# Kernel tuning notes

Hardware: AMD Instinct MI355X
Metric: run time of the kernel (lower is better)

The kernel has to match this reference:

```python
"""Hybrid parallel-branch decoder trunk: DEPTH layers of a Griffin-style gated merge of four causal token mixers.

Each layer: h = RMSNorm(x); one combined input projection of h whose columns are partitioned among
(A) a short gated depthwise conv mixer, (B) forgetting attention (FoX) with QK-norm, (C) an HGRN2 gated
linear recurrence with state expansion, (D) a chunked gMLP spatial-gating mixer, their SiLU gate paths,
and the per-branch per-channel merge-gate logits. Each branch output is multiplied by its SiLU gate,
projected to D_MODEL, weighted by sigmoid(merge gate) and summed; one output projection is added to the
residual. Then a Gemma-3n style per-layer input embedding p[i] is projected, gated by a sigmoid of the
normalised residual, and added.

Inputs:  x (BATCH, SEQ, D_MODEL), p (DEPTH, BATCH, SEQ, PLE_DIM), per-layer stacked parameters.
Output:  (BATCH, SEQ, D_MODEL).
"""
import jax, jax.numpy as jnp
from jax import lax
import numpy as np

D_MODEL = 1024
BATCH = 4
SEQ = 8192
DEPTH = 4

PLE_DIM = 256
N_BRANCH = 4
BRANCH_WIDTH = 256
HEAD_DIM = 64
N_HEADS = BRANCH_WIDTH // HEAD_DIM
CONV_WIDTH = 3
ATTN_BLOCK = 128
GLA_CHUNK = 64
SPATIAL_CHUNK = 128
EPS = 1e-6
MASK_VALUE = -1e30
IN_COLS = 15 * BRANCH_WIDTH + N_HEADS + N_BRANCH * D_MODEL


def _split_points():
    W = BRANCH_WIDTH
    sizes = [W] * 4 + [W] * 4 + [N_HEADS] + [W] * 4 + [W] * 3 + [N_BRANCH * D_MODEL]
    return [int(s) for s in np.cumsum(sizes)[:-1]]


def rms_norm(x, g):
    xf = x.astype(jnp.float32)
    return xf * lax.rsqrt(jnp.mean(xf * xf, axis=-1, keepdims=True) + EPS) * g.astype(jnp.float32)


def group_rms_norm(x, g):
    Bn, S, W = x.shape
    xg = x.astype(jnp.float32).reshape(Bn, S, N_HEADS, HEAD_DIM)
    xg = xg * lax.rsqrt(jnp.mean(xg * xg, axis=-1, keepdims=True) + EPS)
    return (xg * g.astype(jnp.float32).reshape(N_HEADS, HEAD_DIM)).reshape(Bn, S, W)


def short_conv_mixer(x_in, b, c, w, bias):
    S = x_in.shape[1]
    z = c.astype(jnp.float32) * x_in.astype(jnp.float32)
    zp = jnp.pad(z, ((0, 0), (CONV_WIDTH - 1, 0), (0, 0)))
    wf = w.astype(jnp.float32)
    y = zp[:, 0:S] * wf[0]
    for tap in range(1, CONV_WIDTH):
        y = y + zp[:, tap:tap + S] * wf[tap]
    return b.astype(jnp.float32) * (y + bias.astype(jnp.float32))


def forgetting_attention(q, k, v, f_logit, gq, gk):
    Bn, S, _ = q.shape
    f32 = jnp.float32

    def heads(t):
        return t.astype(f32).reshape(Bn, S, N_HEADS, HEAD_DIM).transpose(0, 2, 1, 3)

    qh = rms_norm(heads(q), gq)
    kh = rms_norm(heads(k), gk)
    vh = heads(v)
    cum = jnp.cumsum(jax.nn.log_sigmoid(f_logit.astype(f32)).transpose(0, 2, 1), axis=-1)
    nb = S // ATTN_BLOCK
    qb = qh.reshape(Bn, N_HEADS, nb, ATTN_BLOCK, HEAD_DIM).transpose(2, 0, 1, 3, 4)
    cb = cum.reshape(Bn, N_HEADS, nb, ATTN_BLOCK).transpose(2, 0, 1, 3)
    kpos = jnp.arange(S)
    scale = HEAD_DIM ** -0.5

    def block(args):
        qi, ci, bi = args
        logits = jnp.einsum('bhqd,bhkd->bhqk', qi, kh) * scale + (ci[..., None] - cum[:, :, None, :])
        qpos = bi * ATTN_BLOCK + jnp.arange(ATTN_BLOCK)
        mask = qpos[:, None] >= kpos[None, :]
        probs = jax.nn.softmax(jnp.where(mask, logits, MASK_VALUE), axis=-1)
        return jnp.einsum('bhqk,bhkd->bhqd', probs, vh)

    o = lax.map(block, (qb, cb, jnp.arange(nb)))
    return o.transpose(1, 0, 3, 2, 4).reshape(Bn, S, N_HEADS * HEAD_DIM)


def hgrn2_recurrence(q, f_logit, i_in, lb, gain):
    Bn, S, W = q.shape
    f32 = jnp.float32
    qf = jax.nn.silu(q.astype(f32))
    fl = f_logit.astype(f32)
    lbf = lb.astype(f32)
    log_g = jnp.log(lbf + (1.0 - lbf) * jax.nn.sigmoid(fl))
    kf = (1.0 - lbf) * jax.nn.sigmoid(-fl)
    vf = i_in.astype(f32)
    nc = S // GLA_CHUNK

    def chunks(t):
        return t.reshape(Bn, nc, GLA_CHUNK, N_HEADS, HEAD_DIM).transpose(1, 0, 3, 2, 4)

    causal = jnp.tril(jnp.ones((GLA_CHUNK, GLA_CHUNK), dtype=bool))[:, :, None]

    def step(state, inp):
        qc, kc, vc, gc = inp
        b = jnp.cumsum(gc, axis=2)
        o_inter = jnp.einsum('bhtk,bhkv->bhtv', qc * jnp.exp(b), state)
        diff = b[:, :, :, None, :] - b[:, :, None, :, :]
        decay = jnp.where(causal, jnp.exp(jnp.where(causal, diff, 0.0)), 0.0)
        scores = jnp.einsum('bhtk,bhsk,bhtsk->bhts', qc, kc, decay)
        o_intra = jnp.einsum('bhts,bhsv->bhtv', scores, vc)
        b_last = b[:, :, -1]
        new_state = jnp.exp(b_last)[..., None] * state + jnp.einsum(
            'bhsk,bhsv->bhkv', kc * jnp.exp(b_last[:, :, None] - b), vc)
        return new_state, o_inter + o_intra

    state0 = jnp.zeros((Bn, N_HEADS, HEAD_DIM, HEAD_DIM), f32)
    _, o = lax.scan(step, state0, (chunks(qf), chunks(kf), chunks(vf), chunks(log_g)))
    o = o.transpose(1, 0, 3, 2, 4).reshape(Bn, S, W)
    return group_rms_norm(o, gain)


def spatial_gating_mixer(u, v, gv, w_s, b_s):
    Bn, S, W = u.shape
    vn = group_rms_norm(v, gv).reshape(Bn, S // SPATIAL_CHUNK, SPATIAL_CHUNK, N_HEADS, HEAD_DIM)
    causal = jnp.tril(jnp.ones((SPATIAL_CHUNK, SPATIAL_CHUNK), dtype=jnp.float32))
    w = w_s.astype(jnp.float32) * causal
    s = jnp.einsum('gts,bnsgc->bntgc', w, vn) + b_s.astype(jnp.float32).T[None, None, :, :, None]
    return u.astype(jnp.float32) * s.reshape(Bn, S, W)


def setup_inputs(seed: int = 0) -> dict:
    key = jax.random.key(seed)
    ks = jax.random.split(key, 24)
    W = BRANCH_WIDTH
    n = jax.random.normal
    f32 = jnp.float32
    return {
        "x": n(ks[0], (BATCH, SEQ, D_MODEL), f32),
        "p": n(ks[1], (DEPTH, BATCH, SEQ, PLE_DIM), f32),
        "norm_mix": 1.0 + 0.02 * n(ks[2], (DEPTH, D_MODEL), f32),
        "w_in": n(ks[3], (DEPTH, D_MODEL, IN_COLS), f32) * D_MODEL ** -0.5,
        "conv_w": n(ks[4], (DEPTH, CONV_WIDTH, W), f32) * CONV_WIDTH ** -0.5,
        "conv_b": 0.02 * n(ks[5], (DEPTH, W), f32),
        "fgate_bias": jnp.linspace(1.0, 4.0, N_HEADS, dtype=f32) + 0.1 * n(ks[6], (DEPTH, N_HEADS), f32),
        "q_norm": 1.0 + 0.02 * n(ks[7], (DEPTH, HEAD_DIM), f32),
        "k_norm": 1.0 + 0.02 * n(ks[8], (DEPTH, HEAD_DIM), f32),
        "lb_logits": 0.5 * n(ks[9], (DEPTH, W), f32),
        "hgrn_norm": 1.0 + 0.02 * n(ks[10], (DEPTH, W), f32),
        "sgu_norm": 1.0 + 0.02 * n(ks[11], (DEPTH, W), f32),
        "spatial_w": 0.5 * n(ks[12], (DEPTH, N_HEADS, SPATIAL_CHUNK, SPATIAL_CHUNK), f32) * SPATIAL_CHUNK ** -0.5,
        "spatial_b": 1.0 + 0.02 * n(ks[13], (DEPTH, N_HEADS, SPATIAL_CHUNK), f32),
        "w_up": n(ks[14], (DEPTH, N_BRANCH, W, D_MODEL), f32) * W ** -0.5,
        "merge_b": 0.02 * n(ks[15], (DEPTH, N_BRANCH, D_MODEL), f32),
        "w_o": n(ks[16], (DEPTH, D_MODEL, D_MODEL), f32) * (0.5 * D_MODEL ** -0.5),
        "norm_ple": 1.0 + 0.02 * n(ks[17], (DEPTH, D_MODEL), f32),
        "w_ple_gate": n(ks[18], (DEPTH, D_MODEL, D_MODEL), f32) * D_MODEL ** -0.5,
        "w_ple_proj": n(ks[19], (DEPTH, PLE_DIM, D_MODEL), f32) * (0.5 * PLE_DIM ** -0.5),
    }


def reference(x, p, norm_mix, w_in, conv_w, conv_b, fgate_bias, q_norm, k_norm, lb_logits,
              hgrn_norm, sgu_norm, spatial_w, spatial_b, w_up, merge_b, w_o, norm_ple,
              w_ple_gate, w_ple_proj):
    dt = x.dtype
    Bn, S, _ = x.shape
    splits = _split_points()
    lb_p = jax.nn.softmax(lb_logits.astype(jnp.float32), axis=0)
    lower_bounds = jnp.clip(jnp.cumsum(lb_p, axis=0) - lb_p[0], 0.0, 1.0)
    for li in range(DEPTH):
        h = rms_norm(x, norm_mix[li]).astype(dt)
        z = h @ w_in[li]
        (a_x, a_b, a_c, a_g,
         b_q, b_k, b_v, b_g, b_f,
         c_q, c_f, c_i, c_g,
         d_u, d_v, d_g, m_logits) = jnp.split(z, splits, axis=-1)

        y_a = short_conv_mixer(a_x, a_b, a_c, conv_w[li], conv_b[li]).astype(dt) * jax.nn.silu(a_g)
        y_b = forgetting_attention(b_q, b_k, b_v, b_f + fgate_bias[li], q_norm[li], k_norm[li]).astype(dt) * jax.nn.silu(b_g)
        y_c = hgrn2_recurrence(c_q, c_f, c_i, lower_bounds[li], hgrn_norm[li]).astype(dt) * jax.nn.silu(c_g)
        y_d = spatial_gating_mixer(d_u, d_v, sgu_norm[li], spatial_w[li], spatial_b[li]).astype(dt) * jax.nn.silu(d_g)

        branches = (y_a, y_b, y_c, y_d)
        gate_logits = m_logits.reshape(Bn, S, N_BRANCH, D_MODEL)
        merged = jax.nn.sigmoid(gate_logits[:, :, 0] + merge_b[li, 0]) * (branches[0] @ w_up[li, 0])
        for bi in range(1, N_BRANCH):
            merged = merged + jax.nn.sigmoid(gate_logits[:, :, bi] + merge_b[li, bi]) * (branches[bi] @ w_up[li, bi])
        x = x + merged @ w_o[li]

        hp = rms_norm(x, norm_ple[li]).astype(dt)
        x = x + jax.nn.sigmoid(hp @ w_ple_gate[li]) * (p[li] @ w_ple_proj[li])
    return x
```

## Files before the change

### kernel.hip

```cpp
#include <hip/hip_runtime.h>
#include <hip/hip_cooperative_groups.h>
#include <cstdio>
#include <cstdint>
namespace cg = cooperative_groups;

#define LAS __attribute__((address_space(3)))
typedef unsigned short bf16_t;
typedef short bf16x8 __attribute__((ext_vector_type(8)));
typedef float f32x4 __attribute__((ext_vector_type(4)));
typedef float f32x16 __attribute__((ext_vector_type(16)));
typedef unsigned u32x4 __attribute__((ext_vector_type(4)));
typedef unsigned u32x2 __attribute__((ext_vector_type(2)));

constexpr int MTOK = 32768, DM = 1024, SEQ = 8192, NBAT = 4, BW = 256, NH = 4, HD = 64, DEPTH = 4, PLE = 256, INC = 7940;
constexpr int ZLD = 3840;
constexpr int Z_AX = 0, Z_AB = 256, Z_AC = 512, Z_AG = 768, Z_BQ = 1024, Z_BK = 1280, Z_BV = 1536, Z_BG = 1792,
              Z_CQ = 2048, Z_CF = 2304, Z_CI = 2560, Z_CG = 2816, Z_DU = 3072, Z_DV = 3328, Z_DG = 3584;
constexpr float EPS = 1e-6f, LOG2E = 1.4426950408889634f;
constexpr int NTHR = 512, NWAVES = 8;
constexpr int LDS_BYTES = 147456;

constexpr size_t MiB = 1u << 20;
constexpr size_t WS_WIN = 1 * MiB;
constexpr size_t WS_WUP = 17 * MiB;
// ... 274 lines not shown
    static constexpr bool SUBACC = false;
    bf16_t* O;
    __device__ __forceinline__ void operator()(const Acc& acc, const Unit& u, int wr, int wc, int fr, int fq) const {
        const int row0 = u.pm * BM + wr * 64 + fr, col0 = u.pn * BM + wc * 32 + 8 * fq;
#pragma unroll
        for (int ai = 0; ai < 2; ++ai)
#pragma unroll
            for (int m = 0; m < 4; ++m) { bf16_t* rowp = O + (size_t)(row0 + ai * HALF + m * 16) * DM + col0;
#pragma unroll
                for (int bj = 0; bj < 2; ++bj) *(u32x4*)(rowp + bj * HALF) = pack8(acc[ai][bj][m][0], acc[ai][bj][m][1]); }
    }
};
struct EpiPle {
    static constexpr bool SUBACC = false;
    float* x; const bf16_t* PP; const float* partB; bf16_t* xgn; const float* gain; float* partA; int has_next; const unsigned char* ldsr;
    __device__ __forceinline__ void operator()(const Acc& acc, const Unit& u, int wr, int wc, int fr, int fq) const {
        const int row0 = u.pm * BM + wr * 64 + fr, col0 = u.pn * BM + wc * 32 + 8 * fq; float rs[2][4]; row_rstd_lds(partB, ldsr, u.pm, wr, fr, fq, rs);
        f32x4 gv[2][2];
#pragma unroll
        for (int bj = 0; bj < 2; ++bj)
#pragma unroll
            for (int n = 0; n < 2; ++n) gv[bj][n] = has_next ? *(const f32x4*)(gain + col0 + bj * HALF + 4 * n) : (f32x4){0.f, 0.f, 0.f, 0.f};
#pragma unroll
        for (int ai = 0; ai < 2; ++ai)
#pragma unroll
            for (int m = 0; m < 4; ++m) { const size_t r = (size_t)(row0 + ai * HALF + m * 16); float ss = 0.f; const float s = rs[ai][m];
#pragma unroll
                for (int bj = 0; bj < 2; ++bj) { const size_t off = r * DM + col0 + bj * HALF;
                    f32x4 p0, p1; unpack8(*(const u32x4*)(PP + off), p0, p1);
                    f32x4 v0 = *(const f32x4*)(x + off), v1 = *(const f32x4*)(x + off + 4);
#pragma unroll
                    for (int e = 0; e < 4; ++e) { v0[e] += sigm(acc[ai][bj][m][0][e] * s) * p0[e]; v1[e] += sigm(acc[ai][bj][m][1][e] * s) * p1[e]; }
                    *(f32x4*)(x + off) = v0; *(f32x4*)(x + off + 4) = v1;
                    if (has_next) {
                        ss += (v0[0] * v0[0] + v0[1] * v0[1]) + (v0[2] * v0[2] + v0[3] * v0[3]) + (v1[0] * v1[0] + v1[1] * v1[1]) + (v1[2] * v1[2] + v1[3] * v1[3]);
                        *(u32x4*)(xgn + off) = pack8(v0 * gv[bj][0], v1 * gv[bj][1]); } }
                if (has_next) { ss += __shfl_xor(ss, 16); ss += __shfl_xor(ss, 32);
                    if (fq == 0) partA[(size_t)(u.pn * 4 + wc) * MTOK + r] = ss; } }
    }
};
}

struct Args { const float* in[20]; float* out; unsigned char* ws; };
enum { I_X = 0, I_P, I_NMIX, I_WIN, I_CONVW, I_CONVB, I_FGB, I_QN, I_KN, I_LB, I_HGN, I_SGN, I_SPW, I_SPB, I_WUP, I_MB, I_WO, I_NPLE, I_WPG, I_WPP };

__device__ __forceinline__ Args load_args() {
    const volatile __attribute__((address_space(4))) unsigned long long* kp = (const volatile __attribute__((address_space(4))) unsigned long long*)__builtin_amdgcn_kernarg_segment_ptr();
    Args r;
#pragma unroll
    for (int i = 0; i < 20; ++i) r.in[i] = (const float*)kp[i];
    r.out = (float*)kp[20]; r.ws = (unsigned char*)kp[21]; return r;
}
__device__ __forceinline__ void transpose_item(const float* W, int ldw, int K, bf16_t* WT, int drow0, int k0, int srccol, float* scr, int lane) {
    float tv[32];
#pragma unroll
    for (int i = 0; i < 32; ++i) { const int kk = 2 * i + (lane >> 5); tv[i] = (srccol >= 0) ? W[(size_t)(k0 + kk) * ldw + srccol] : 0.f; }
#pragma unroll
    for (int i = 0; i < 32; ++i) { const int kk = 2 * i + (lane >> 5); scr[kk * 33 + (lane & 31)] = tv[i]; }
    asm volatile("s_waitcnt lgkmcnt(0)" ::: "memory");
    const int c = lane & 7;
#pragma unroll
    for (int j = 0; j < 4; ++j) { const int n = (lane >> 3) + 8 * j; const float* s = scr + (8 * c) * 33 + n;
        u32x4 o; o.x = pk2(s[0 * 33], s[1 * 33]); o.y = pk2(s[2 * 33], s[3 * 33]); o.z = pk2(s[4 * 33], s[5 * 33]); o.w = pk2(s[6 * 33], s[7 * 33]);
        *(u32x4*)(WT + (size_t)(drow0 + n) * K + k0 + 8 * c) = o; }
    asm volatile("s_waitcnt lgkmcnt(0)" ::: "memory");
}
__device__ __forceinline__ void convert_win_item(const Args& a, int L, int item, float* scr, int lane) {
    const int kb = item >> 8, db = item & 255, l5 = lane & 31;
    int src;
    if (db < 64) src = 32 * db + l5; else if (db < 120) src = 32 * db + 4 + l5; else if (db == 120) src = (l5 < 4) ? 2048 + l5 : -1; else if (db < 128) src = -1; else src = 3844 + 32 * (db - 128) + l5;
    transpose_item(a.in[I_WIN] + (size_t)L * DM * INC, INC, DM, (bf16_t*)(a.ws + WS_WIN), 32 * db, 64 * kb, src, scr, lane);
}
__device__ __forceinline__ void convert_small_item(const Args& a, int item, float* scr, int lane) {
    const int L = item / 1664; int r = item % 1664; const int l5 = lane & 31;
    if (r < 512) { const int b = r >> 7, q = r & 127, kb = q >> 5, nb = q & 31;
        transpose_item(a.in[I_WUP] + (size_t)(L * 4 + b) * BW * DM, DM, BW, (bf16_t*)(a.ws + WS_WUP) + (size_t)(L * 4 + b) * DM * BW, 32 * nb, 64 * kb, 32 * nb + l5, scr, lane); return; }
    r -= 512;
    if (r < 512) { const int kb = r >> 5, nb = r & 31;
        transpose_item(a.in[I_WO] + (size_t)L * DM * DM, DM, DM, (bf16_t*)(a.ws + WS_WO) + (size_t)L * DM * DM, 32 * nb, 64 * kb, 32 * nb + l5, scr, lane); return; }
    r -= 512;
    if (r < 512) { const int kb = r >> 5, nb = r & 31;
        transpose_item(a.in[I_WPG] + (size_t)L * DM * DM, DM, DM, (bf16_t*)(a.ws + WS_WPG) + (size_t)L * DM * DM, 32 * nb, 64 * kb, 32 * nb + l5, scr, lane); return; }
    r -= 512;
    { const int kb = r >> 5, nb = r & 31;
        transpose_item(a.in[I_WPP] + (size_t)L * PLE * DM, DM, PLE, (bf16_t*)(a.ws + WS_WPP) + (size_t)L * DM * PLE, 32 * nb, 64 * kb, 32 * nb + l5, scr, lane); }
}
__device__ __forceinline__ void convert_p(const Args& a, int L) {
    const float* src = a.in[I_P] + (size_t)L * MTOK * PLE; bf16_t* dst = (bf16_t*)(a.ws + WS_PBF);
    const size_t N = (size_t)MTOK * PLE / 8, stride = (size_t)gridDim.x * NTHR, g0 = (size_t)blockIdx.x * NTHR + opq(threadIdx.x);
    if (N % (4 * stride) == 0) {
        for (size_t i = g0; i < N; i += 4 * stride) { f32x4 v[4][2];
#pragma unroll
            for (int q = 0; q < 4; ++q) { v[q][0] = *(const f32x4*)(src + (i + q * stride) * 8); v[q][1] = *(const f32x4*)(src + (i + q * stride) * 8 + 4); }
#pragma unroll
            for (int q = 0; q < 4; ++q) *(u32x4*)(dst + (i + q * stride) * 8) = pack8(v[q][0], v[q][1]); }
    } else for (size_t i = g0; i < N; i += stride) { const f32x4 v0 = *(const f32x4*)(src + i * 8), v1 = *(const f32x4*)(src + i * 8 + 4); *(u32x4*)(dst + i * 8) = pack8(v0, v1); }
}

__device__ __forceinline__ void conv_item(const bf16_t* Z, bf16_t* Y, const float* cw, const float* cb, int idx) {
    const int t = idx >> 5, c = (idx & 31) * 8, s = t & (SEQ - 1);
    const bf16_t* zr = Z + (size_t)t * ZLD;
    f32x4 acc0 = (f32x4){0.f, 0.f, 0.f, 0.f}, acc1 = acc0;
#pragma unroll
    for (int tap = 0; tap < 3; ++tap) { const int back = (2 - tap) <= s ? (2 - tap) : 0; const float on = (2 - tap) <= s ? 1.f : 0.f;
        f32x4 x0, x1, c0, c1; unpack8(*(const u32x4*)(zr - (size_t)back * ZLD + Z_AX + c), x0, x1); unpack8(*(const u32x4*)(zr - (size_t)back * ZLD + Z_AC + c), c0, c1);
        const f32x4 w0 = *(const f32x4*)(cw + tap * BW + c) * on, w1 = *(const f32x4*)(cw + tap * BW + c + 4) * on;
        acc0 += x0 * c0 * w0; acc1 += x1 * c1 * w1; }
    f32x4 b0, b1, g0, g1; unpack8(*(const u32x4*)(zr + Z_AB + c), b0, b1); unpack8(*(const u32x4*)(zr + Z_AG + c), g0, g1);
    acc0 = b0 * (acc0 + *(const f32x4*)(cb + c)) * silu4(g0); acc1 = b1 * (acc1 + *(const f32x4*)(cb + c + 4)) * silu4(g1);
    *(u32x4*)(Y + (size_t)t * DM + c) = pack8(acc0, acc1);
}
__device__ __forceinline__ void conv_branch(const Args& a, int li) {
    const bf16_t* Z = (const bf16_t*)(a.ws + WS_ZG); bf16_t* Y = (bf16_t*)(a.ws + WS_BUFY);
    const float* cw = a.in[I_CONVW] + (size_t)li * 3 * BW; const float* cb = a.in[I_CONVB] + (size_t)li * BW;
    const int N = MTOK * 32, stride = gridDim.x * NTHR, g0 = blockIdx.x * NTHR + opq(threadIdx.x);
    if (N % (4 * stride) == 0) { for (int base = g0; base < N; base += 4 * stride) {
#pragma unroll
        for (int q = 0; q < 4; ++q) conv_item(Z, Y, cw, cb, base + q * stride); } }
    else for (int idx = g0; idx < N; idx += stride) conv_item(Z, Y, cw, cb, idx);
}
__device__ __forceinline__ void qk_item(bf16_t* Z, const float* gq, const float* gk, int idx) {
    const int t = idx >> 5, h = (idx >> 3) & 3, l8 = idx & 7;
    bf16_t* qp = Z + (size_t)t * ZLD + Z_BQ + 64 * h + 8 * l8; bf16_t* kp = Z + (size_t)t * ZLD + Z_BK + 64 * h + 8 * l8;
    f32x4 q0, q1, k0, k1; unpack8(*(const u32x4*)qp, q0, q1); unpack8(*(const u32x4*)kp, k0, k1);
    float sq = (q0[0] * q0[0] + q0[1] * q0[1]) + (q0[2] * q0[2] + q0[3] * q0[3]) + (q1[0] * q1[0] + q1[1] * q1[1]) + (q1[2] * q1[2] + q1[3] * q1[3]);
    float sk = (k0[0] * k0[0] + k0[1] * k0[1]) + (k0[2] * k0[2] + k0[3] * k0[3]) + (k1[0] * k1[0] + k1[1] * k1[1]) + (k1[2] * k1[2] + k1[3] * k1[3]);
    sq = DPP_ADD(sq, 0xB1); sk = DPP_ADD(sk, 0xB1); sq = DPP_ADD(sq, 0x4E); sk = DPP_ADD(sk, 0x4E);
    sq += __shfl_xor(sq, 4); sk += __shfl_xor(sk, 4);
    const float rq = __builtin_amdgcn_rsqf(sq * (1.0f / HD) + EPS) * (0.125f * LOG2E), rk = __builtin_amdgcn_rsqf(sk * (1.0f / HD) + EPS);
    const f32x4 gq0 = *(const f32x4*)(gq + 8 * l8), gq1 = *(const f32x4*)(gq + 8 * l8 + 4), gk0 = *(const f32x4*)(gk + 8 * l8), gk1 = *(const f32x4*)(gk + 8 * l8 + 4);
    *(u32x4*)qp = pack8(q0 * gq0 * rq, q1 * gq1 * rq); *(u32x4*)kp = pack8(k0 * gk0 * rk, k1 * gk1 * rk);
}
__device__ __forceinline__ void qk_norm(const Args& a, int li) {
    bf16_t* Z = (bf16_t*)(a.ws + WS_ZG); const float* gq = a.in[I_QN] + li * HD; const float* gk = a.in[I_KN] + li * HD;
    const int N = MTOK * 32, stride = gridDim.x * NTHR, g0 = blockIdx.x * NTHR + opq(threadIdx.x);
    if (N % (4 * stride) == 0) { for (int base = g0; base < N; base += 4 * stride) {
#pragma unroll
        for (int q = 0; q < 4; ++q) qk_item(Z, gq, gk, base + q * stride); } }
    else for (int idx = g0; idx < N; idx += stride) qk_item(Z, gq, gk, idx);
}
__device__ __forceinline__ void v_transpose(const Args& a, unsigned char* lds) {
    const bf16_t* Z = (const bf16_t*)(a.ws + WS_ZG); bf16_t* VT = (bf16_t*)(a.ws + WS_VT);
    const int tid = opq(threadIdx.x); const int kv = tid >> 3, dg = tid & 7;
    int u = blockIdx.x, buf = 0;
    u32x4 reg = (u32x4){0u, 0u, 0u, 0u};
    if (u < 2048) { const int bh = u >> 7, tb = u & 127; reg = *(const u32x4*)(Z + (size_t)((bh >> 2) * SEQ + 64 * tb + kv) * ZLD + Z_BV + 64 * (bh & 3) + 8 * dg); }
    for (; u < 2048; u += gridDim.x) {
        bf16_t* tile = (bf16_t*)lds + buf * (64 * 72);
        const int bh = u >> 7, tb = u & 127;
// ... 94 lines not shown
    for (int u = blockIdx.x; u < 1024; u += gridDim.x) {
        const int ci = u >> 2, g = u & 3; const size_t row0 = (size_t)ci * 128;
        const float* gv = a.in[I_SGN] + li * BW + 64 * g;
        if (g != gloaded) { const float* wsrc = a.in[I_SPW] + ((size_t)li * NH + g) * 128 * 128; gloaded = g;
#pragma unroll
            for (int i = 0; i < 4; ++i) { const int e8 = i * NTHR + tid, t = e8 >> 4, s0 = (e8 & 15) * 8;
                f32x4 w0 = *(const f32x4*)(wsrc + t * 128 + s0), w1 = *(const f32x4*)(wsrc + t * 128 + s0 + 4);
#pragma unroll
                for (int j = 0; j < 4; ++j) { if (s0 + j > t) w0[j] = 0.f; if (s0 + 4 + j > t) w1[j] = 0.f; }
                *(u32x4*)(WB + t * 136 + s0) = pack8(w0, w1); } }
#pragma unroll
        for (int pass = 0; pass < 2; ++pass) { const int r = (tid >> 3) + 64 * pass, l8 = tid & 7;
            f32x4 v0, v1; unpack8(*(const u32x4*)(Z + (row0 + r) * ZLD + Z_DV + 64 * g + 8 * l8), v0, v1);
            float ss = (v0[0] * v0[0] + v0[1] * v0[1]) + (v0[2] * v0[2] + v0[3] * v0[3]) + (v1[0] * v1[0] + v1[1] * v1[1]) + (v1[2] * v1[2] + v1[3] * v1[3]);
#pragma unroll
            for (int o = 1; o < 8; o <<= 1) ss += __shfl_xor(ss, o);
            const float rstd = 1.0f / sqrtf(ss * (1.0f / HD) + EPS);
            v0 = v0 * rstd * *(const f32x4*)(gv + 8 * l8); v1 = v1 * rstd * *(const f32x4*)(gv + 8 * l8 + 4);
#pragma unroll
            for (int j = 0; j < 4; ++j) { VT[(8 * l8 + j) * 136 + r] = (bf16_t)f2bf(v0[j]); VT[(8 * l8 + 4 + j) * 136 + r] = (bf16_t)f2bf(v1[j]); } }
        __syncthreads();
        { const int tb = wid >> 1, cb = wid & 1;
          f32x16 acc;
#pragma unroll
          for (int r = 0; r < 16; ++r) acc[r] = 0.f;
          const bf16_t* ap = VT + (32 * cb + r32) * 136 + 8 * hi; const bf16_t* bp = WB + (32 * tb + r32) * 136 + 8 * hi;
          for (int ks = 0; ks < 2 * (tb + 1); ++ks) acc = __builtin_amdgcn_mfma_f32_32x32x16_bf16(*(const bf16x8*)(ap + 16 * ks), *(const bf16x8*)(bp + 16 * ks), acc, 0, 0, 0);
          const int t = 32 * tb + r32; const float bs = a.in[I_SPB][((size_t)li * NH + g) * 128 + t];
#pragma unroll
          for (int rr = 0; rr < 4; ++rr) { const int c0 = 32 * cb + 8 * rr + 4 * hi;
              const bf16_t* zr = Z + (row0 + t) * ZLD + 64 * g + c0; const u32x2 uw = *(const u32x2*)(zr + Z_DU), gw = *(const u32x2*)(zr + Z_DG);
              const float o0 = bflo(uw.x) * (acc[4 * rr + 0] + bs) * silu(bflo(gw.x)), o1 = bfhi(uw.x) * (acc[4 * rr + 1] + bs) * silu(bfhi(gw.x)),
                          o2 = bflo(uw.y) * (acc[4 * rr + 2] + bs) * silu(bflo(gw.y)), o3 = bfhi(uw.y) * (acc[4 * rr + 3] + bs) * silu(bfhi(gw.y));
              *(u32x2*)(Y + (row0 + t) * DM + 768 + 64 * g + c0) = (u32x2){pk2(o0, o1), pk2(o2, o3)}; } }
        __syncthreads();
    }
}
__device__ __forceinline__ void hgrn_scan(const Args& a, int unit) {
    float* U = (float*)(a.ws + WS_U); const float* dvec = (const float*)(a.ws + WS_DVEC);
    const int bh = unit >> 3, e = (unit & 7) * 512 + opq(threadIdx.x), k = e >> 6;
    float st = 0.f;
    for (int c0 = 0; c0 < 128; c0 += 32) { float uv[32], dv[32];
#pragma unroll
        for (int j = 0; j < 32; ++j) { uv[j] = U[((size_t)(bh * 128 + c0 + j)) * 4096 + e]; dv[j] = dvec[(size_t)(bh * 128 + c0 + j) * 64 + k]; }
#pragma unroll
        for (int j = 0; j < 32; ++j) { U[((size_t)(bh * 128 + c0 + j)) * 4096 + e] = st; st = dv[j] * st + uv[j]; } }
}
__device__ __forceinline__ int pi32(int m) { return (m & 19) | ((m >> 1) & 4) | ((m << 1) & 8); }
__device__ __forceinline__ void attn_unit(const Args& a, int li, unsigned char* lds, int b, int h, int qb) {
    const bf16_t* Z = (const bf16_t*)(a.ws + WS_ZG); const bf16_t* VT = (const bf16_t*)(a.ws + WS_VT); bf16_t* Y = (bf16_t*)(a.ws + WS_BUFY);
    const float* cum = (const float*)(a.ws + WS_CUM); const float* btot = (const float*)(a.ws + WS_BTOT);
    unsigned char* Ks = lds; unsigned char* Vs = lds + 18432; float* cks = (float*)(lds + 36864); float* offs = (float*)(lds + 37376); float* tmp = (float*)(lds + 37504);
    float* thrp = (float*)(lds + 37632); int* cntp = (int*)(lds + 37636);
    const int tid = opq(threadIdx.x), lane = tid & 63, wid = tid >> 6, r32 = lane & 31, hi = lane >> 5;
    const size_t rowb = (size_t)b * SEQ; const int t0 = 256 * qb, bh = b * 4 + h;
    if (tid < 32) tmp[tid] = btot[(b * 32 + tid) * 4 + h];
    if (wid == 1) { float mq = fabsf(a.in[I_QN][li * HD + lane]), mk = fabsf(a.in[I_KN][li * HD + lane]);
#pragma unroll
        for (int o = 1; o < 64; o <<= 1) { mq = fmaxf(mq, __shfl_xor(mq, o)); mk = fmaxf(mk, __shfl_xor(mk, o)); }
        if (lane == 0) { *thrp = 32.0f + 2.0f * 1.02f * 8.0f * mq * mk; *cntp = 0; } }
    __syncthreads();
    if (tid == 0) { float run = 0.f; for (int i = 0; i < 32; ++i) { offs[i] = run; run += tmp[i]; } }
    __syncthreads();
    { const float cq0 = offs[qb] + cum[(rowb + t0) * 4 + h];
      if (tid < 4 * qb) { const int tl = 64 * tid + 63; const float cl = offs[tl >> 8] + cum[(rowb + tl) * 4 + h]; if (cq0 - cl < -(*thrp)) atomicAdd(cntp, 1); } }
    __syncthreads();
    const int jstart = *cntp, jend = 4 * qb + 3;
    const int tq = t0 + 32 * wid + r32;
    const float cq2 = (offs[qb] + cum[(rowb + tq) * 4 + h]) * LOG2E;
    bf16x8 qr[4];
#pragma unroll
    for (int d0 = 0; d0 < 4; ++d0) qr[d0] = *(const bf16x8*)(Z + (rowb + tq) * ZLD + Z_BQ + 64 * h + 16 * d0 + 8 * hi);
    f32x16 o0, o1;
#pragma unroll
    for (int r = 0; r < 16; ++r) { o0[r] = 0.f; o1[r] = 0.f; }
    float mrun = -1e30f, lrun = 0.f;
    const int srow = tid >> 3, sc8 = tid & 7;
    const bf16_t* kgp = Z + (rowb + srow) * ZLD + Z_BK + 64 * h + 8 * sc8;
    const bf16_t* vgp = VT + ((size_t)bh * 64 + srow) * SEQ + 8 * sc8;
    const int krow = pi32(r32);
    u32x4 kA = *(const u32x4*)(kgp + (size_t)(64 * jstart) * ZLD), vA = *(const u32x4*)(vgp + 64 * jstart), kB = kA, vB = vA;
    float cA = 0.f, cB = 0.f;
    if (tid < 64) { const int t = 64 * jstart + tid; cA = -(offs[t >> 8] + cum[(rowb + t) * 4 + h]) * LOG2E; }
    if (jstart + 1 <= jend) { kB = *(const u32x4*)(kgp + (size_t)(64 * (jstart + 1)) * ZLD); vB = *(const u32x4*)(vgp + 64 * (jstart + 1));
        if (tid < 64) { const int t = 64 * (jstart + 1) + tid; cB = -(offs[t >> 8] + cum[(rowb + t) * 4 + h]) * LOG2E; } }
#define ATT_STEP(KR, VR, CR, JT, BUF) do { const int jt_ = (JT); \
        unsigned char* Kb = Ks + (BUF) * 9216; unsigned char* Vb = Vs + (BUF) * 9216; float* cb = cks + (BUF) * 64; \
        *(u32x4*)(Kb + srow * 144 + sc8 * 16) = KR; *(u32x4*)(Vb + srow * 144 + sc8 * 16) = VR; if (tid < 64) cb[tid] = CR; \
        __syncthreads(); \
        if (jt_ + 2 <= jend) { KR = *(const u32x4*)(kgp + (size_t)(64 * (jt_ + 2)) * ZLD); VR = *(const u32x4*)(vgp + 64 * (jt_ + 2)); \
            if (tid < 64) { const int t = 64 * (jt_ + 2) + tid; CR = -(offs[t >> 8] + cum[(rowb + t) * 4 + h]) * LOG2E; } } \
        const int tile_lo = 64 * jt_, wq_lo = t0 + 32 * wid; \
        if (tile_lo <= wq_lo + 31) { \
            f32x16 p0, p1; \
            _Pragma("unroll") for (int r = 0; r < 16; ++r) { p0[r] = cq2; p1[r] = cq2; } \
            _Pragma("unroll") for (int d0 = 0; d0 < 4; ++d0) { \
                const bf16x8 k0 = *(const bf16x8*)(Kb + krow * 144 + 32 * d0 + 16 * hi), k1 = *(const bf16x8*)(Kb + (32 + krow) * 144 + 32 * d0 + 16 * hi); \
                p0 = __builtin_amdgcn_mfma_f32_32x32x16_bf16(k0, qr[d0], p0, 0, 0, 0); p1 = __builtin_amdgcn_mfma_f32_32x32x16_bf16(k1, qr[d0], p1, 0, 0, 0); } \
            const bool need_mask = (tile_lo + 63 > wq_lo); \
            float rm = -1e30f; \
            _Pragma("unroll") for (int g = 0; g < 4; ++g) { \
                const int kv0 = 32 * (g >> 1) + 16 * (g & 1) + 8 * hi; const f32x4 c0 = *(const f32x4*)(cb + kv0), c1 = *(const f32x4*)(cb + kv0 + 4); \
                _Pragma("unroll") for (int e = 0; e < 8; ++e) { const float ck = e < 4 ? c0[e & 3] : c1[e & 3]; const int r = (g & 1) * 8 + e; \
                    float s = (g < 2 ? p0[r] : p1[r]) + ck; \
                    if (need_mask && (tile_lo + kv0 + e > tq)) s = -1e30f; \
                    if (g < 2) p0[r] = s; else p1[r] = s; rm = fmaxf(rm, s); } } \
            rm = fmaxf(rm, __shfl_xor(rm, 32)); \
            const float mnew = fmaxf(mrun, rm), alpha = __builtin_amdgcn_exp2f(mrun - mnew); mrun = mnew; \
            float ls = 0.f; \
            _Pragma("unroll") for (int r = 0; r < 16; ++r) { p0[r] = __builtin_amdgcn_exp2f(p0[r] - mnew); p1[r] = __builtin_amdgcn_exp2f(p1[r] - mnew); ls += p0[r] + p1[r]; } \
            lrun = lrun * alpha + ls; \
            _Pragma("unroll") for (int r = 0; r < 16; ++r) { o0[r] *= alpha; o1[r] *= alpha; } \
            bf16x8 pa[4]; \
            _Pragma("unroll") for (int j = 0; j < 4; ++j) { u32x4 w; \
                if (j < 2) { w.x = pk2(p0[8 * (j & 1) + 0], p0[8 * (j & 1) + 1]); w.y = pk2(p0[8 * (j & 1) + 2], p0[8 * (j & 1) + 3]); w.z = pk2(p0[8 * (j & 1) + 4], p0[8 * (j & 1) + 5]); w.w = pk2(p0[8 * (j & 1) + 6], p0[8 * (j & 1) + 7]); } \
                else { w.x = pk2(p1[8 * (j & 1) + 0], p1[8 * (j & 1) + 1]); w.y = pk2(p1[8 * (j & 1) + 2], p1[8 * (j & 1) + 3]); w.z = pk2(p1[8 * (j & 1) + 4], p1[8 * (j & 1) + 5]); w.w = pk2(p1[8 * (j & 1) + 6], p1[8 * (j & 1) + 7]); } \
                pa[j] = __builtin_bit_cast(bf16x8, w); } \
            _Pragma("unroll") for (int j = 0; j < 4; ++j) { \
                const bf16x8 v0 = *(const bf16x8*)(Vb + r32 * 144 + (16 * j + 8 * hi) * 2), v1 = *(const bf16x8*)(Vb + (32 + r32) * 144 + (16 * j + 8 * hi) * 2); \
                o0 = __builtin_amdgcn_mfma_f32_32x32x16_bf16(v0, pa[j], o0, 0, 0, 0); o1 = __builtin_amdgcn_mfma_f32_32x32x16_bf16(v1, pa[j], o1, 0, 0, 0); } \
        } } while (0)
    for (int jt = jstart; jt <= jend; jt += 2) {
        ATT_STEP(kA, vA, cA, jt, 0);
        if (jt + 1 <= jend) ATT_STEP(kB, vB, cB, jt + 1, 1);
    }
#undef ATT_STEP
    lrun += __shfl_xor(lrun, 32);
    const float rl = 1.0f / lrun;
    const bf16_t* zg = Z + (rowb + tq) * ZLD + Z_BG + 64 * h; bf16_t* yr = Y + (rowb + tq) * DM + 256 + 64 * h;
#pragma unroll
    for (int dh = 0; dh < 2; ++dh)
#pragma unroll
        for (int rr = 0; rr < 4; ++rr) { const int d = 32 * dh + 8 * rr + 4 * hi; const u32x2 gw = *(const u32x2*)(zg + d);
            const float g0 = silu(bflo(gw.x)), g1 = silu(bfhi(gw.x)), g2 = silu(bflo(gw.y)), g3 = silu(bfhi(gw.y));
            const float v0 = (dh ? o1[4 * rr + 0] : o0[4 * rr + 0]) * rl * g0, v1 = (dh ? o1[4 * rr + 1] : o0[4 * rr + 1]) * rl * g1,
                        v2 = (dh ? o1[4 * rr + 2] : o0[4 * rr + 2]) * rl * g2, v3 = (dh ? o1[4 * rr + 3] : o0[4 * rr + 3]) * rl * g3;
            *(u32x2*)(yr + d) = (u32x2){pk2(v0, v1), pk2(v2, v3)}; }
    __syncthreads();
}
__device__ __forceinline__ void hgrn_out(const Args& a, int li, unsigned char* lds) {
    const bf16_t* Z = (const bf16_t*)(a.ws + WS_ZG); const float* U = (const float*)(a.ws + WS_U); bf16_t* Y = (bf16_t*)(a.ws + WS_BUFY);
    const int tid = opq(threadIdx.x), lane = tid & 63, wave = tid >> 6, kg = lane & 3, vg = lane >> 2;
    float* wl = (float*)(lds + wave * 10240);
    for (int u = blockIdx.x * NWAVES + wave; u < 2048; u += gridDim.x * NWAVES) {
        const int bh = u >> 7, ch = u & 127, b = bh >> 2, h = bh & 3; const size_t row0 = (size_t)b * SEQ + 64 * ch;
        const float lb = hgrn_lb(a.in[I_LB], li, 64 * h + lane);
        const float gain = a.in[I_HGN][li * BW + 64 * h + lane];
        const bf16_t* zb = Z + row0 * ZLD + 64 * h + lane;
        bf16_t rq[8], rf[8], ri[8], rg[8];
#pragma unroll
        for (int j = 0; j < 8; ++j) { rq[j] = zb[(size_t)j * ZLD + Z_CQ]; rf[j] = zb[(size_t)j * ZLD + Z_CF]; ri[j] = zb[(size_t)j * ZLD + Z_CI]; rg[j] = zb[(size_t)j * ZLD + Z_CG]; }
        f32x2 S[8][4];
        { const float* up = U + (size_t)u * 4096 + 4 * vg;
#pragma unroll
          for (int kp = 0; kp < 8; ++kp) { const f32x4 r0 = *(const f32x4*)(up + (16 * kg + 2 * kp) * 64), r1 = *(const f32x4*)(up + (16 * kg + 2 * kp + 1) * 64);
#pragma unroll
              for (int vv = 0; vv < 4; ++vv) S[kp][vv] = (f32x2){r0[vv], r1[vv]}; } }
        for (int tb = 0; tb < 8; ++tb) {
            asm volatile("" ::: "memory");
#pragma unroll
            for (int j = 0; j < 8; ++j) { const float q = bflo(rq[j]), f = bflo(rf[j]), vi = bflo(ri[j]), gt = bflo(rg[j]);
                const float sg = sigm(f);
                wl[(j * 5 + 0) * 64 + lane] = lb + (1.f - lb) * sg; wl[(j * 5 + 1) * 64 + lane] = (1.f - lb) * (1.f - sg); wl[(j * 5 + 2) * 64 + lane] = silu(q);
                wl[(j * 5 + 3) * 64 + lane] = vi; wl[(j * 5 + 4) * 64 + lane] = silu(gt) * gain; }
            if (tb < 7) {
#pragma unroll
                for (int j = 0; j < 8; ++j) { const size_t o = (size_t)(8 * (tb + 1) + j) * ZLD; rq[j] = zb[o + Z_CQ]; rf[j] = zb[o + Z_CF]; ri[j] = zb[o + Z_CI]; rg[j] = zb[o + Z_CG]; } }
            asm volatile("" ::: "memory");
#pragma unroll
            for (int j = 0; j < 8; ++j) { f32x4 g4[4], kf4[4], q4[4];
#pragma unroll
                for (int i = 0; i < 4; ++i) { g4[i] = *(const f32x4*)(wl + (j * 5 + 0) * 64 + 16 * kg + 4 * i); kf4[i] = *(const f32x4*)(wl + (j * 5 + 1) * 64 + 16 * kg + 4 * i); q4[i] = *(const f32x4*)(wl + (j * 5 + 2) * 64 + 16 * kg + 4 * i); }
                const f32x4 v4 = *(const f32x4*)(wl + (j * 5 + 3) * 64 + 4 * vg), gt4 = *(const f32x4*)(wl + (j * 5 + 4) * 64 + 4 * vg);
                f32x4 o;
#pragma unroll
                for (int vv = 0; vv < 4; ++vv) { const f32x2 vvv = (f32x2){v4[vv], v4[vv]}; f32x2 o2 = (f32x2){0.f, 0.f};
#pragma unroll
// ... 67 lines not shown
            XB_SPIN(xb_ld(&bar[XB_XGEN(b.x)]) == gen, bar);
            __builtin_amdgcn_fence(__ATOMIC_ACQUIRE, "agent");
            asm volatile("s_waitcnt vmcnt(0)" ::: "memory");
        }
    }
    __syncthreads();
}

#ifndef PHM
#define PHM 0xFFFF
#endif
#define PH(b) ((PHM >> (b)) & 1)
#ifndef REP_P1
#define REP_P1 1
#endif
#ifndef REP_SYNC
#define REP_SYNC 0
#endif
#ifndef REP_ATT
#define REP_ATT 1
#endif
#ifndef REP_HO
#define REP_HO 1
#endif
#ifndef REP_P2A
#define REP_P2A 1
#endif
#ifndef REP_P3A
#define REP_P3A 1
#endif
#ifndef REP_P3B
#define REP_P3B 1
#endif
__global__ void __launch_bounds__(NTHR, 2) mega_fwd(Args a) {
    extern __shared__ __attribute__((aligned(16))) unsigned char lds_raw[];
    cg::grid_group grid = cg::this_grid();
    LAS unsigned char* ldsl = (LAS unsigned char*)lds_raw;
    const int tid = threadIdx.x, lane = tid & 63, wave = tid >> 6;
    const int G = gridDim.x, bx = blockIdx.x;
    unsigned char* ws = a.ws;
    bf16_t* WIN = (bf16_t*)(ws + WS_WIN); bf16_t* BUFH = (bf16_t*)(ws + WS_BUFH); bf16_t* BUFY = (bf16_t*)(ws + WS_BUFY); bf16_t* ZG = (bf16_t*)(ws + WS_ZG);
    float* SSA = (float*)(ws + WS_SSA); float* SSB = (float*)(ws + WS_SSB);
    float* scr = (float*)(lds_raw + wave * 16384);
    const int gw = bx * NWAVES + wave, NGW = G * NWAVES;
    if (tid < 2) ((volatile LAS unsigned*)(ldsl + 131072 + 128))[tid] = 0u;
    __syncthreads();
    const XcdBarrier xbar = xcd_barrier_post((unsigned*)ws, (volatile LAS unsigned*)(ldsl + 131072 + 128));
#define GSYNC() xcd_barrier(xbar)

    if (PH(0)) {
    for (int it = gw; it < 6656; it += NGW) convert_small_item(a, it, scr, lane);
    for (int it = gw; it < 4096; it += NGW) convert_win_item(a, 0, it, scr, lane);
    convert_p(a, 0);
    { const f32x4* gr = (const f32x4*)a.in[I_NMIX] + lane; f32x4 gg[4];
#pragma unroll
      for (int j = 0; j < 4; ++j) gg[j] = gr[64 * j];
      const int rstep = (MTOK % (4 * NGW) == 0) ? 4 : 1;
      for (int m0 = gw; m0 < MTOK; m0 += rstep * NGW) {
        f32x4 v[4][4];
#pragma unroll
        for (int q = 0; q < 4; ++q) if (q < rstep) { const f32x4* xr = (const f32x4*)(a.in[I_X] + (size_t)(m0 + q * NGW) * DM) + lane;
#pragma unroll
            for (int j = 0; j < 4; ++j) v[q][j] = xr[64 * j]; }
#pragma unroll
        for (int q = 0; q < 4; ++q) if (q < rstep) { const int m = m0 + q * NGW; float sq = 0.f;
            u32x2* o8 = (u32x2*)(BUFH + (size_t)m * DM) + lane;
#pragma unroll
            for (int j = 0; j < 4; ++j) { const f32x4 x4 = v[q][j]; sq += (x4[0] * x4[0] + x4[1] * x4[1]) + (x4[2] * x4[2] + x4[3] * x4[3]);
                o8[64 * j] = (u32x2){pk2(x4[0] * gg[j][0], x4[1] * gg[j][1]), pk2(x4[2] * gg[j][2], x4[3] * gg[j][3])}; }
#pragma unroll
            for (int o = 1; o < 64; o <<= 1) sq += __shfl_xor(sq, o);
            if (lane < 16) SSA[(size_t)lane * MTOK + m] = lane == 0 ? sq : 0.f; }
      }
    }
    }
    grid.sync();

    for (int li = 0; li < DEPTH; ++li) {
        for (int rep = 0; rep < REP_P1; ++rep) if (PH(1)) { pg8::Gemm g{BUFH, WIN, DM, DM, DM, 0, 0}; pg8::StaticOrder S; S.init(MTOK, 4096, G, bx);
          pg8::stage_rstd(SSA, S, lds_raw);
          pg8::EpiZ E{ZG, (float*)(ws + WS_FLOG), SSA, lds_raw};
          pg8::gemm_phase(ldsl, g, S, E); }
        GSYNC();
        for (int rep = 0; rep < REP_P2A; ++rep) {
        if (PH(2)) conv_branch(a, li);
        if (PH(3) && rep == 0) qk_norm(a, li);
        if (PH(4)) v_transpose(a, lds_raw);
        if (PH(5)) cum_local(a, li, lds_raw);
        if (PH(6)) hgrn_local(a, li, lds_raw);
        if (PH(7)) spatial_branch(a, li, lds_raw);
        }
        GSYNC();
        if (PH(8)) if (bx >= G - 128) { hgrn_scan(a, bx - (G - 128));
            asm volatile("s_waitcnt vmcnt(0)" ::: "memory"); __syncthreads();
            if (threadIdx.x == 0) { __builtin_amdgcn_fence(__ATOMIC_RELEASE, "agent"); asm volatile("s_waitcnt vmcnt(0)" ::: "memory");
                __hip_atomic_fetch_add((unsigned*)(ws + 45056) + li * 64, 1u, __ATOMIC_RELAXED, __HIP_MEMORY_SCOPE_AGENT); } }
        if (PH(9)) {
            unsigned* qctr = (unsigned*)(ws + 32768) + li * 64; int* qslot = (int*)(lds_raw + 37640);
            for (;;) {
                if (threadIdx.x == 0) *qslot = (int)__hip_atomic_fetch_add(qctr, 1u, __ATOMIC_RELAXED, __HIP_MEMORY_SCOPE_AGENT);
                __syncthreads();
                const int q = *qslot;
                __syncthreads();
                if (q >= 512) break;
                attn_unit(a, li, lds_raw, q & 3, 3 - (q >> 7), 31 - ((q & 127) >> 2));
            }
        }
        if (threadIdx.x == 0) { unsigned* fl = (unsigned*)(ws + 45056) + li * 64; unsigned sp = 0u;
            while (__hip_atomic_load(fl, __ATOMIC_RELAXED, __HIP_MEMORY_SCOPE_AGENT) < 128u) { __builtin_amdgcn_s_sleep(2); if (++sp > (1u << 22)) break; }
            __builtin_amdgcn_fence(__ATOMIC_ACQUIRE, "agent"); asm volatile("s_waitcnt vmcnt(0)" ::: "memory"); }
        __syncthreads();
        for (int rep = 0; rep < REP_HO; ++rep) if (PH(10)) hgrn_out(a, li, lds_raw);
        GSYNC();
        for (int hf = 0; hf < 2; ++hf) {
            for (int rep = 0; rep < REP_P3A; ++rep) if (PH(11)) { pg8::Gemm g{BUFH, WIN + (size_t)4096 * DM, DM, DM, DM, 0, 0}; pg8::StaticOrder S; S.init(MTOK / 2, 4096, G, bx, hf * (MTOK / 512));
              pg8::stage_rstd(SSA, S, lds_raw);
              pg8::EpiGate E{ZG, SSA, a.in[I_MB] + (size_t)li * 4096, lds_raw};
              pg8::gemm_phase(ldsl, g, S, E); }
            GSYNC();
            for (int rep = 0; rep < REP_P3B; ++rep) if (PH(12)) { pg8::Gemm g{BUFY, (const bf16_t*)(ws + WS_WUP) + (size_t)li * 4 * DM * BW, DM, BW, BW, (size_t)BW * 2, (size_t)DM * BW * 2}; pg8::SubOrder S; S.so.init(MTOK / 2, DM, G, bx, hf * (MTOK / 512));
              pg8::EpiMerge E{ZG, BUFH};
              pg8::gemm_phase(ldsl, g, S, E); }
        }
        GSYNC();
        if (PH(13)) { pg8::Gemm g{BUFH, (const bf16_t*)(ws + WS_WO) + (size_t)li * DM * DM, DM, DM, DM, 0, 0}; pg8::StaticOrder S; S.init(MTOK, DM, G, bx);
          pg8::EpiWo E{li == 0 ? a.in[I_X] : (const float*)a.out, a.out, BUFY, a.in[I_NPLE] + (size_t)li * DM, SSB};
// ... 38 lines not shown
```

Before: 5.431 ms.

## Reverse attention tile order with dynamic early exit and lazy rescale

The forgetting-attention loop now walks key tiles from the diagonal backwards. Each step it checks whether the accumulated decay makes every remaining earlier tile negligible compared with the running per-wave row minimum of the max, and stops if so, skipping tiles the static threshold did not already cut. The online-softmax rescale of o and l is now done only when some lane's max actually increases. The weight-transpose, p-conversion and initial RMSNorm prologues are also simplified by dropping their manual register batching and unroll-by-4 loops, which may reduce memory-level parallelism in those prologue phases.

```diff
diff --git a/kernel.hip b/kernel.hip
--- a/kernel.hip
+++ b/kernel.hip
@@ -350,11 +350,8 @@
     r.out = (float*)kp[20]; r.ws = (unsigned char*)kp[21]; return r;
 }
 __device__ __forceinline__ void transpose_item(const float* W, int ldw, int K, bf16_t* WT, int drow0, int k0, int srccol, float* scr, int lane) {
-    float tv[32];
-#pragma unroll
-    for (int i = 0; i < 32; ++i) { const int kk = 2 * i + (lane >> 5); tv[i] = (srccol >= 0) ? W[(size_t)(k0 + kk) * ldw + srccol] : 0.f; }
-#pragma unroll
-    for (int i = 0; i < 32; ++i) { const int kk = 2 * i + (lane >> 5); scr[kk * 33 + (lane & 31)] = tv[i]; }
+#pragma unroll 8
+    for (int i = 0; i < 32; ++i) { const int kk = 2 * i + (lane >> 5); scr[kk * 33 + (lane & 31)] = (srccol >= 0) ? W[(size_t)(k0 + kk) * ldw + srccol] : 0.f; }
     asm volatile("s_waitcnt lgkmcnt(0)" ::: "memory");
     const int c = lane & 7;
 #pragma unroll
@@ -385,14 +382,8 @@
 }
 __device__ __forceinline__ void convert_p(const Args& a, int L) {
     const float* src = a.in[I_P] + (size_t)L * MTOK * PLE; bf16_t* dst = (bf16_t*)(a.ws + WS_PBF);
-    const size_t N = (size_t)MTOK * PLE / 8, stride = (size_t)gridDim.x * NTHR, g0 = (size_t)blockIdx.x * NTHR + opq(threadIdx.x);
-    if (N % (4 * stride) == 0) {
-        for (size_t i = g0; i < N; i += 4 * stride) { f32x4 v[4][2];
-#pragma unroll
-            for (int q = 0; q < 4; ++q) { v[q][0] = *(const f32x4*)(src + (i + q * stride) * 8); v[q][1] = *(const f32x4*)(src + (i + q * stride) * 8 + 4); }
-#pragma unroll
-            for (int q = 0; q < 4; ++q) *(u32x4*)(dst + (i + q * stride) * 8) = pack8(v[q][0], v[q][1]); }
-    } else for (size_t i = g0; i < N; i += stride) { const f32x4 v0 = *(const f32x4*)(src + i * 8), v1 = *(const f32x4*)(src + i * 8 + 4); *(u32x4*)(dst + i * 8) = pack8(v0, v1); }
+    for (size_t i = (size_t)blockIdx.x * NTHR + opq(threadIdx.x); i < (size_t)MTOK * PLE / 8; i += (size_t)gridDim.x * NTHR) {
+        const f32x4 v0 = *(const f32x4*)(src + i * 8), v1 = *(const f32x4*)(src + i * 8 + 4); *(u32x4*)(dst + i * 8) = pack8(v0, v1); }
 }
 
 __device__ __forceinline__ void conv_item(const bf16_t* Z, bf16_t* Y, const float* cw, const float* cb, int idx) {
@@ -593,18 +584,21 @@
     const float* cum = (const float*)(a.ws + WS_CUM); const float* btot = (const float*)(a.ws + WS_BTOT);
     unsigned char* Ks = lds; unsigned char* Vs = lds + 18432; float* cks = (float*)(lds + 36864); float* offs = (float*)(lds + 37376); float* tmp = (float*)(lds + 37504);
     float* thrp = (float*)(lds + 37632); int* cntp = (int*)(lds + 37636);
+    float* xfl = (float*)(lds + 37664); float* wmin = (float*)(lds + 37696); float* cend2 = (float*)(lds + 37760);
     const int tid = opq(threadIdx.x), lane = tid & 63, wid = tid >> 6, r32 = lane & 31, hi = lane >> 5;
     const size_t rowb = (size_t)b * SEQ; const int t0 = 256 * qb, bh = b * 4 + h;
     if (tid < 32) tmp[tid] = btot[(b * 32 + tid) * 4 + h];
     if (wid == 1) { float mq = fabsf(a.in[I_QN][li * HD + lane]), mk = fabsf(a.in[I_KN][li * HD + lane]);
 #pragma unroll
         for (int o = 1; o < 64; o <<= 1) { mq = fmaxf(mq, __shfl_xor(mq, o)); mk = fmaxf(mk, __shfl_xor(mk, o)); }
-        if (lane == 0) { *thrp = 32.0f + 2.0f * 1.02f * 8.0f * mq * mk; *cntp = 0; } }
+        if (lane == 0) { *thrp = 32.0f + 2.0f * 1.02f * 8.0f * mq * mk; *cntp = 0; xfl[0] = 1.02f * 8.0f * mq * mk * LOG2E; }
+        if (lane < 16) wmin[lane] = -1e30f; }
     __syncthreads();
     if (tid == 0) { float run = 0.f; for (int i = 0; i < 32; ++i) { offs[i] = run; run += tmp[i]; } }
     __syncthreads();
     { const float cq0 = offs[qb] + cum[(rowb + t0) * 4 + h];
-      if (tid < 4 * qb) { const int tl = 64 * tid + 63; const float cl = offs[tl >> 8] + cum[(rowb + tl) * 4 + h]; if (cq0 - cl < -(*thrp)) atomicAdd(cntp, 1); } }
+      if (tid == 0) xfl[1] = cq0 * LOG2E;
+      if (tid < 4 * qb) { const int tl = 64 * tid + 63; const float cl = offs[tl >> 8] + cum[(rowb + tl) * 4 + h]; cend2[tid] = cl * LOG2E; if (cq0 - cl < -(*thrp)) atomicAdd(cntp, 1); } }
     __syncthreads();
     const int jstart = *cntp, jend = 4 * qb + 3;
     const int tq = t0 + 32 * wid + r32;
@@ -620,17 +614,21 @@
     const bf16_t* kgp = Z + (rowb + srow) * ZLD + Z_BK + 64 * h + 8 * sc8;
     const bf16_t* vgp = VT + ((size_t)bh * 64 + srow) * SEQ + 8 * sc8;
     const int krow = pi32(r32);
-    u32x4 kA = *(const u32x4*)(kgp + (size_t)(64 * jstart) * ZLD), vA = *(const u32x4*)(vgp + 64 * jstart), kB = kA, vB = vA;
+    u32x4 kA = *(const u32x4*)(kgp + (size_t)(64 * jend) * ZLD), vA = *(const u32x4*)(vgp + 64 * jend), kB = kA, vB = vA;
     float cA = 0.f, cB = 0.f;
-    if (tid < 64) { const int t = 64 * jstart + tid; cA = -(offs[t >> 8] + cum[(rowb + t) * 4 + h]) * LOG2E; }
-    if (jstart + 1 <= jend) { kB = *(const u32x4*)(kgp + (size_t)(64 * (jstart + 1)) * ZLD); vB = *(const u32x4*)(vgp + 64 * (jstart + 1));
-        if (tid < 64) { const int t = 64 * (jstart + 1) + tid; cB = -(offs[t >> 8] + cum[(rowb + t) * 4 + h]) * LOG2E; } }
+    if (tid < 64) { const int t = 64 * jend + tid; cA = -(offs[t >> 8] + cum[(rowb + t) * 4 + h]) * LOG2E; }
+    if (jend - 1 >= jstart) { kB = *(const u32x4*)(kgp + (size_t)(64 * (jend - 1)) * ZLD); vB = *(const u32x4*)(vgp + 64 * (jend - 1));
+        if (tid < 64) { const int t = 64 * (jend - 1) + tid; cB = -(offs[t >> 8] + cum[(rowb + t) * 4 + h]) * LOG2E; } }
+    const float qkb2 = xfl[0], cq02 = xfl[1];
+    bool stop = false; int par = 0;
 #define ATT_STEP(KR, VR, CR, JT, BUF) do { const int jt_ = (JT); \
         unsigned char* Kb = Ks + (BUF) * 9216; unsigned char* Vb = Vs + (BUF) * 9216; float* cb = cks + (BUF) * 64; \
         *(u32x4*)(Kb + srow * 144 + sc8 * 16) = KR; *(u32x4*)(Vb + srow * 144 + sc8 * 16) = VR; if (tid < 64) cb[tid] = CR; \
         __syncthreads(); \
-        if (jt_ + 2 <= jend) { KR = *(const u32x4*)(kgp + (size_t)(64 * (jt_ + 2)) * ZLD); VR = *(const u32x4*)(vgp + 64 * (jt_ + 2)); \
-            if (tid < 64) { const int t = 64 * (jt_ + 2) + tid; CR = -(offs[t >> 8] + cum[(rowb + t) * 4 + h]) * LOG2E; } } \
+        { const float* wm = wmin + 8 * (par ^ 1); const float mmin = fminf(fminf(fminf(wm[0], wm[1]), fminf(wm[2], wm[3])), fminf(fminf(wm[4], wm[5]), fminf(wm[6], wm[7]))); \
+          const int jn = jt_ - 1; stop = (jn >= jstart) && (jn < 4 * qb) && (qkb2 + cq02 - cend2[jn < 0 ? 0 : jn] < mmin - 32.0f * LOG2E); } \
+        if (jt_ - 2 >= jstart) { KR = *(const u32x4*)(kgp + (size_t)(64 * (jt_ - 2)) * ZLD); VR = *(const u32x4*)(vgp + 64 * (jt_ - 2)); \
+            if (tid < 64) { const int t = 64 * (jt_ - 2) + tid; CR = -(offs[t >> 8] + cum[(rowb + t) * 4 + h]) * LOG2E; } } \
         const int tile_lo = 64 * jt_, wq_lo = t0 + 32 * wid; \
         if (tile_lo <= wq_lo + 31) { \
             f32x16 p0, p1; \
@@ -647,11 +645,13 @@
                     if (need_mask && (tile_lo + kv0 + e > tq)) s = -1e30f; \
                     if (g < 2) p0[r] = s; else p1[r] = s; rm = fmaxf(rm, s); } } \
             rm = fmaxf(rm, __shfl_xor(rm, 32)); \
-            const float mnew = fmaxf(mrun, rm), alpha = __builtin_amdgcn_exp2f(mrun - mnew); mrun = mnew; \
+            const float mnew = fmaxf(mrun, rm); \
+            if (__any(rm > mrun)) { const float alpha = __builtin_amdgcn_exp2f(mrun - mnew); lrun *= alpha; \
+                _Pragma("unroll") for (int r = 0; r < 16; ++r) { o0[r] *= alpha; o1[r] *= alpha; } } \
+            mrun = mnew; \
             float ls = 0.f; \
             _Pragma("unroll") for (int r = 0; r < 16; ++r) { p0[r] = __builtin_amdgcn_exp2f(p0[r] - mnew); p1[r] = __builtin_amdgcn_exp2f(p1[r] - mnew); ls += p0[r] + p1[r]; } \
-            lrun = lrun * alpha + ls; \
-            _Pragma("unroll") for (int r = 0; r < 16; ++r) { o0[r] *= alpha; o1[r] *= alpha; } \
+            lrun += ls; \
             bf16x8 pa[4]; \
             _Pragma("unroll") for (int j = 0; j < 4; ++j) { u32x4 w; \
                 if (j < 2) { w.x = pk2(p0[8 * (j & 1) + 0], p0[8 * (j & 1) + 1]); w.y = pk2(p0[8 * (j & 1) + 2], p0[8 * (j & 1) + 3]); w.z = pk2(p0[8 * (j & 1) + 4], p0[8 * (j & 1) + 5]); w.w = pk2(p0[8 * (j & 1) + 6], p0[8 * (j & 1) + 7]); } \
@@ -660,10 +660,14 @@
             _Pragma("unroll") for (int j = 0; j < 4; ++j) { \
                 const bf16x8 v0 = *(const bf16x8*)(Vb + r32 * 144 + (16 * j + 8 * hi) * 2), v1 = *(const bf16x8*)(Vb + (32 + r32) * 144 + (16 * j + 8 * hi) * 2); \
                 o0 = __builtin_amdgcn_mfma_f32_32x32x16_bf16(v0, pa[j], o0, 0, 0, 0); o1 = __builtin_amdgcn_mfma_f32_32x32x16_bf16(v1, pa[j], o1, 0, 0, 0); } \
-        } } while (0)
-    for (int jt = jstart; jt <= jend; jt += 2) {
+        } \
+        { float wm_ = mrun; _Pragma("unroll") for (int o_ = 1; o_ < 32; o_ <<= 1) wm_ = fminf(wm_, __shfl_xor(wm_, o_)); if (lane == 0) wmin[8 * par + wid] = wm_; } \
+        par ^= 1; } while (0)
+    for (int jt = jend; jt >= jstart; jt -= 2) {
         ATT_STEP(kA, vA, cA, jt, 0);
-        if (jt + 1 <= jend) ATT_STEP(kB, vB, cB, jt + 1, 1);
+        if (jt - 1 < jstart || stop) break;
+        ATT_STEP(kB, vB, cB, jt - 1, 1);
+        if (stop) break;
     }
 #undef ATT_STEP
     lrun += __shfl_xor(lrun, 32);
@@ -837,26 +841,15 @@
     for (int it = gw; it < 6656; it += NGW) convert_small_item(a, it, scr, lane);
     for (int it = gw; it < 4096; it += NGW) convert_win_item(a, 0, it, scr, lane);
     convert_p(a, 0);
-    { const f32x4* gr = (const f32x4*)a.in[I_NMIX] + lane; f32x4 gg[4];
-#pragma unroll
-      for (int j = 0; j < 4; ++j) gg[j] = gr[64 * j];
-      const int rstep = (MTOK % (4 * NGW) == 0) ? 4 : 1;
-      for (int m0 = gw; m0 < MTOK; m0 += rstep * NGW) {
-        f32x4 v[4][4];
-#pragma unroll
-        for (int q = 0; q < 4; ++q) if (q < rstep) { const f32x4* xr = (const f32x4*)(a.in[I_X] + (size_t)(m0 + q * NGW) * DM) + lane;
-#pragma unroll
-            for (int j = 0; j < 4; ++j) v[q][j] = xr[64 * j]; }
-#pragma unroll
-        for (int q = 0; q < 4; ++q) if (q < rstep) { const int m = m0 + q * NGW; float sq = 0.f;
-            u32x2* o8 = (u32x2*)(BUFH + (size_t)m * DM) + lane;
-#pragma unroll
-            for (int j = 0; j < 4; ++j) { const f32x4 x4 = v[q][j]; sq += (x4[0] * x4[0] + x4[1] * x4[1]) + (x4[2] * x4[2] + x4[3] * x4[3]);
-                o8[64 * j] = (u32x2){pk2(x4[0] * gg[j][0], x4[1] * gg[j][1]), pk2(x4[2] * gg[j][2], x4[3] * gg[j][3])}; }
-#pragma unroll
-            for (int o = 1; o < 64; o <<= 1) sq += __shfl_xor(sq, o);
-            if (lane < 16) SSA[(size_t)lane * MTOK + m] = lane == 0 ? sq : 0.f; }
-      }
+    for (int m = gw; m < MTOK; m += NGW) {
+        const f32x4* xr = (const f32x4*)(a.in[I_X] + (size_t)m * DM) + lane; const f32x4* gr = (const f32x4*)a.in[I_NMIX] + lane; float s = 0.f;
+        u32x2* o8 = (u32x2*)(BUFH + (size_t)m * DM) + lane;
+#pragma unroll
+        for (int j = 0; j < 4; ++j) { const f32x4 v = xr[64 * j], gg = gr[64 * j]; s += (v[0] * v[0] + v[1] * v[1]) + (v[2] * v[2] + v[3] * v[3]);
+            o8[64 * j] = (u32x2){pk2(v[0] * gg[0], v[1] * gg[1]), pk2(v[2] * gg[2], v[3] * gg[3])}; }
+#pragma unroll
+        for (int o = 1; o < 64; o <<= 1) s += __shfl_xor(s, o);
+        if (lane < 16) SSA[(size_t)lane * MTOK + m] = lane == 0 ? s : 0.f;
     }
     }
     grid.sync();
```

Measured after the change: 5.425 ms. No clear change (-0.1%).
